# Optimization experiments

Hardware: AMD Instinct MI355X
Metric: run time of the kernel (lower is better)

The kernel has to match this reference:

```python
"""Streaming hybrid encoder trunk: one inference step for two request groups sharing weights.

Each layer: x + W_out( concat_groups( branch_out * silu(gate) ) ) with a single pre-RMSNorm and a
single combined input projection whose columns are partitioned among two parallel head groups:
  group A: differential attention (4 heads, qk head dim 64, value dim 128) with ALiBi and the
           block-causal chunk mask (CHUNK = 64);
  group B: HGRN2 gated linear recurrence (4 heads, 128x128 state per head) in chunkwise form with
           exact per-frame causality.
A final RMSNorm follows the stack.

Inputs:
  x_prompt  (BATCH, SEQ, D_MODEL)            first SEQ frames of BATCH new streams (positions 0..SEQ-1)
  x_sample  (DEC_BATCH, DEC_SEQ, D_MODEL)    next frames of DEC_BATCH running streams
  cache_k   (DEPTH, DEC_BATCH, PAST_LEN, ATTN_HEADS, 2*ATTN_HEAD_DIM)  keys [k1|k2] of the past frames
  cache_v   (DEPTH, DEC_BATCH, PAST_LEN, ATTN_HEADS, 2*ATTN_HEAD_DIM)  values of the past frames
  state_h   (DEPTH, DEC_BATCH, REC_HEADS, REC_KEY_DIM, REC_VAL_DIM)   HGRN2 recurrent state
  weights: norm_g (DEPTH,D_MODEL), w_in (DEPTH,D_MODEL,PROJ_WIDTH), lambda_qk (DEPTH,4,ATTN_HEAD_DIM),
           subln_g (DEPTH,2*ATTN_HEAD_DIM), rec_lb (DEPTH+1,REC_HEADS*REC_KEY_DIM),
           rec_norm_g (DEPTH,REC_VAL_DIM), w_out (DEPTH,D_MIX,D_MODEL), final_g (D_MODEL,)

Output tuple:
  y_prompt        (BATCH, SEQ, D_MODEL)
  y_sample        (DEC_BATCH, DEC_SEQ, D_MODEL)
  new_k_prompt    (DEPTH, BATCH, SEQ, ATTN_HEADS, 2*ATTN_HEAD_DIM)
  new_v_prompt    (DEPTH, BATCH, SEQ, ATTN_HEADS, 2*ATTN_HEAD_DIM)
  new_h_prompt    (DEPTH, BATCH, REC_HEADS, REC_KEY_DIM, REC_VAL_DIM)
  new_k_sample    (DEPTH, DEC_BATCH, DEC_SEQ, ATTN_HEADS, 2*ATTN_HEAD_DIM)
  new_v_sample    (DEPTH, DEC_BATCH, DEC_SEQ, ATTN_HEADS, 2*ATTN_HEAD_DIM)
  new_h_sample    (DEPTH, DEC_BATCH, REC_HEADS, REC_KEY_DIM, REC_VAL_DIM)
"""
import math
import jax
import jax.numpy as jnp
from jax import lax

D_MODEL = 1024
BATCH = 2
SEQ = 16384
DEPTH = 1
DEC_BATCH = 8
DEC_SEQ = 64
PAST_LEN = 1024

CHUNK = 64
ATTN_HEADS = 4
ATTN_HEAD_DIM = D_MODEL // 16
D_ATTN_QK = ATTN_HEADS * 2 * ATTN_HEAD_DIM
D_ATTN = ATTN_HEADS * 2 * ATTN_HEAD_DIM
REC_HEADS = 4
REC_KEY_DIM = D_MODEL // 8
REC_VAL_DIM = D_MODEL // 8
D_REC_K = REC_HEADS * REC_KEY_DIM
D_REC = REC_HEADS * REC_VAL_DIM
D_MIX = D_ATTN + D_REC
SPLIT_SIZES = (D_ATTN_QK, D_ATTN_QK, D_ATTN, D_ATTN, D_REC_K, D_REC_K, D_REC, D_REC)
PROJ_WIDTH = 2 * D_ATTN_QK + 2 * D_ATTN + 2 * D_REC_K + 2 * D_REC
Q_BLOCK = 128
EPS = 1e-6
ATTN_SCALE = ATTN_HEAD_DIM ** -0.5


def _rmsnorm(x, g):
    xf = x.astype(jnp.float32)
    y = xf * lax.rsqrt(jnp.mean(xf * xf, axis=-1, keepdims=True) + EPS)
    return (y * g.astype(jnp.float32)).astype(x.dtype)


def _project(xn, w):
    u = xn @ w
    parts, start = [], 0
    for size in SPLIT_SIZES:
        parts.append(u[..., start:start + size])
        start += size
    return parts


def _attn_heads(qa, ka, va):
    b, s = qa.shape[:2]
    q = qa.reshape(b, s, ATTN_HEADS, 2, ATTN_HEAD_DIM)
    k = ka.reshape(b, s, ATTN_HEADS, 2, ATTN_HEAD_DIM)
    v = va.reshape(b, s, ATTN_HEADS, 2 * ATTN_HEAD_DIM)
    return q, k, v


def _diff_attend(q, k, v, q_pos, k_pos, lam, slopes):
    scores = jnp.einsum('bqhmd,bkhmd->bhmqk', q, k).astype(jnp.float32) * ATTN_SCALE
    dist = jnp.abs(q_pos[:, None] - k_pos[None, :]).astype(jnp.float32)
    bias = -slopes[:, None, None, None] * dist
    visible = (k_pos[None, :] // CHUNK) <= (q_pos[:, None] // CHUNK)
    scores = jnp.where(visible, scores + bias, -jnp.inf)
    p = jax.nn.softmax(scores, axis=-1)
    a = p[:, :, 0] - lam * p[:, :, 1]
    return jnp.einsum('bhqk,bkhe->bqhe', a.astype(v.dtype), v)


def _diff_attn_blocked(q, k, v, lam, slopes):
    b, s = q.shape[:2]
    nblk = s // Q_BLOCK
    qb = jnp.moveaxis(q.reshape(b, nblk, Q_BLOCK, ATTN_HEADS, 2, ATTN_HEAD_DIM), 1, 0)
    k_pos = jnp.arange(s, dtype=jnp.int32)
    q_pos = k_pos.reshape(nblk, Q_BLOCK)

    def one_block(args):
        q_blk, qp = args
        return _diff_attend(q_blk, k, v, qp, k_pos, lam, slopes)

    out = lax.map(one_block, (qb, q_pos))
    return jnp.moveaxis(out, 0, 1).reshape(b, s, ATTN_HEADS, 2 * ATTN_HEAD_DIM)


def _rec_inputs(qr, fr, ir, lb):
    b, s = qr.shape[:2]
    f32 = jnp.float32

    def heads(t, d):
        return jnp.swapaxes(t.reshape(b, s, REC_HEADS, d), 1, 2)

    fpre = fr.astype(f32)
    log_f = jnp.logaddexp(jnp.log(lb), jnp.log1p(-lb) + jax.nn.log_sigmoid(fpre))
    key = (1.0 - lb) * jax.nn.sigmoid(-fpre)
    q = jax.nn.silu(qr.astype(f32))
    return heads(q, REC_KEY_DIM), heads(key, REC_KEY_DIM), heads(log_f, REC_KEY_DIM), heads(ir.astype(f32), REC_VAL_DIM)


def _rec_chunk(state, q, k, log_f, v):
    c = q.shape[2]
    cum = jnp.cumsum(log_f, axis=2)
    causal = jnp.tril(jnp.ones((c, c), dtype=bool))
    diff = cum[:, :, :, None, :] - cum[:, :, None, :, :]
    decay = jnp.exp(jnp.where(causal[None, None, :, :, None], diff, -jnp.inf))
    scores = jnp.einsum('bhtsd,bhsd->bhts', decay * q[:, :, :, None, :], k)
    o = jnp.einsum('bhts,bhsv->bhtv', scores, v) + jnp.einsum('bhtd,bhdv->bhtv', q * jnp.exp(cum), state)
    last = cum[:, :, -1:, :]
    new_state = jnp.exp(last[:, :, 0, :, None]) * state + jnp.einsum('bhsd,bhsv->bhdv', k * jnp.exp(last - cum), v)
    return new_state, o


def _rec_scan(q, k, log_f, v):
    b, h, s, _ = q.shape
    nc = s // CHUNK

    def chunks(t):
        return jnp.moveaxis(t.reshape(b, h, nc, CHUNK, t.shape[-1]), 2, 0)

    s0 = jnp.zeros((b, h, REC_KEY_DIM, REC_VAL_DIM), jnp.float32)

    def step(state, inp):
        return _rec_chunk(state, *inp)

    s_fin, o = lax.scan(step, s0, (chunks(q), chunks(k), chunks(log_f), chunks(v)))
    return s_fin, jnp.moveaxis(o, 0, 2).reshape(b, h, s, REC_VAL_DIM)


def _merge(oa, orec, za, zr, sub_g, rec_g, lam_init, w_out_l):
    b, s = za.shape[:2]
    oa = _rmsnorm(oa, sub_g) * (1.0 - lam_init)
    orec = _rmsnorm(jnp.swapaxes(orec, 1, 2), rec_g)
    mix = jnp.concatenate([
        oa.reshape(b, s, D_ATTN) * jax.nn.silu(za),
        orec.reshape(b, s, D_REC).astype(za.dtype) * jax.nn.silu(zr)], axis=-1)
    return mix @ w_out_l


def setup_inputs(seed: int = 0) -> dict:
    key = jax.random.key(seed)
    ks = jax.random.split(key, 13)
    nrm = jax.random.normal
    f32 = jnp.float32
    return {
        'x_prompt': nrm(ks[0], (BATCH, SEQ, D_MODEL), f32),
        'x_sample': nrm(ks[1], (DEC_BATCH, DEC_SEQ, D_MODEL), f32),
        'cache_k': nrm(ks[2], (DEPTH, DEC_BATCH, PAST_LEN, ATTN_HEADS, 2 * ATTN_HEAD_DIM), f32),
        'cache_v': nrm(ks[3], (DEPTH, DEC_BATCH, PAST_LEN, ATTN_HEADS, 2 * ATTN_HEAD_DIM), f32),
        'state_h': 0.5 * nrm(ks[4], (DEPTH, DEC_BATCH, REC_HEADS, REC_KEY_DIM, REC_VAL_DIM), f32),
        'norm_g': 1.0 + 0.02 * nrm(ks[5], (DEPTH, D_MODEL), f32),
        'w_in': nrm(ks[6], (DEPTH, D_MODEL, PROJ_WIDTH), f32) * D_MODEL ** -0.5,
        'lambda_qk': 0.1 * nrm(ks[7], (DEPTH, 4, ATTN_HEAD_DIM), f32),
        'subln_g': 1.0 + 0.02 * nrm(ks[8], (DEPTH, 2 * ATTN_HEAD_DIM), f32),
        'rec_lb': 0.1 * nrm(ks[9], (DEPTH + 1, D_REC_K), f32),
        'rec_norm_g': 1.0 + 0.02 * nrm(ks[10], (DEPTH, REC_VAL_DIM), f32),
        'w_out': nrm(ks[11], (DEPTH, D_MIX, D_MODEL), f32) * D_MIX ** -0.5,
        'final_g': 1.0 + 0.02 * nrm(ks[12], (D_MODEL,), f32),
    }


def reference(x_prompt, x_sample, cache_k, cache_v, state_h, norm_g, w_in, lambda_qk, subln_g, rec_lb, rec_norm_g, w_out, final_g):
    f32 = jnp.float32
    slopes = jnp.exp2(-8.0 * jnp.arange(1, ATTN_HEADS + 1, dtype=f32) / ATTN_HEADS)
    lb_all = jnp.cumsum(jax.nn.softmax(rec_lb.astype(f32), axis=0), axis=0)
    bp, sp = x_prompt.shape[:2]
    bs, ts = x_sample.shape[:2]
    past = cache_k.shape[2]
    hp, hs = x_prompt, x_sample
    kp_l, vp_l, sp_l, ks_l, vs_l, ss_l = [], [], [], [], [], []
    for l in range(DEPTH):
        lam_init = 0.8 - 0.6 * math.exp(-0.3 * l)
        lq = lambda_qk[l].astype(f32)
        lam = jnp.exp(jnp.sum(lq[0] * lq[1])) - jnp.exp(jnp.sum(lq[2] * lq[3])) + lam_init
        lb = lb_all[l]

        qa, ka, va, za, qr, fr, ir, zr = _project(_rmsnorm(hp, norm_g[l]), w_in[l])
        q, k, v = _attn_heads(qa, ka, va)
        oa = _diff_attn_blocked(q, k, v, lam, slopes)
        rq, rk, rlf, rv = _rec_inputs(qr, fr, ir, lb)
        h_p, orec = _rec_scan(rq, rk, rlf, rv)
        hp = hp + _merge(oa, orec, za, zr, subln_g[l], rec_norm_g[l], lam_init, w_out[l])
        kp_l.append(k.reshape(bp, sp, ATTN_HEADS, 2 * ATTN_HEAD_DIM))
        vp_l.append(v)
        sp_l.append(h_p)

        qa, ka, va, za, qr, fr, ir, zr = _project(_rmsnorm(hs, norm_g[l]), w_in[l])
        q, k, v = _attn_heads(qa, ka, va)
        k_all = jnp.concatenate([cache_k[l].reshape(bs, past, ATTN_HEADS, 2, ATTN_HEAD_DIM).astype(k.dtype), k], axis=1)
        v_all = jnp.concatenate([cache_v[l].astype(v.dtype), v], axis=1)
        q_pos = past + jnp.arange(ts, dtype=jnp.int32)
        k_pos = jnp.arange(past + ts, dtype=jnp.int32)
        oa = _diff_attend(q, k_all, v_all, q_pos, k_pos, lam, slopes)
        rq, rk, rlf, rv = _rec_inputs(qr, fr, ir, lb)
        h_s, orec = _rec_chunk(state_h[l].astype(f32), rq, rk, rlf, rv)
        hs = hs + _merge(oa, orec, za, zr, subln_g[l], rec_norm_g[l], lam_init, w_out[l])
        ks_l.append(k.reshape(bs, ts, ATTN_HEADS, 2 * ATTN_HEAD_DIM))
        vs_l.append(v)
        ss_l.append(h_s)

    y_prompt = _rmsnorm(hp, final_g)
    y_sample = _rmsnorm(hs, final_g)
    new_k_prompt = jnp.stack(kp_l, axis=0)
    new_v_prompt = jnp.stack(vp_l, axis=0)
    new_h_prompt = jnp.stack(sp_l, axis=0)
    new_k_sample = jnp.stack(ks_l, axis=0)
    new_v_sample = jnp.stack(vs_l, axis=0)
    new_h_sample = jnp.stack(ss_l, axis=0)
    return (y_prompt, y_sample, new_k_prompt, new_v_prompt, new_h_prompt, new_k_sample, new_v_sample, new_h_sample)
```

## Files before the change

### kernel.hip

```cpp
#include <hip/hip_runtime.h>
#include <hip/hip_cooperative_groups.h>
#include <cstdio>
namespace cg = cooperative_groups;

#define DI __device__ __forceinline__
typedef unsigned short u16;
using bf16x8 = __attribute__((ext_vector_type(8))) short;
using s16x4  = __attribute__((ext_vector_type(4))) short;
using f32x16 = __attribute__((ext_vector_type(16))) float;
using f32x4  = __attribute__((ext_vector_type(4))) float;
using f32x2  = __attribute__((ext_vector_type(2))) float;
using u32x4  = __attribute__((ext_vector_type(4))) unsigned;
using u32x2  = __attribute__((ext_vector_type(2))) unsigned;
typedef __bf16 bf2_t __attribute__((ext_vector_type(2)));

#define MFMA(a, b, c) __builtin_amdgcn_mfma_f32_32x32x16_bf16((a), (b), (c), 0, 0, 0)

static constexpr int NTOK = 33280;
static constexpr int NPTOK = 32768;
static constexpr int KVROWS = 32768 + 8 * 1088;
static constexpr int NITEM = 2080;
static constexpr size_t OFF_Y = 0;
static constexpr size_t OFF_NKP = 34078720;
static constexpr size_t OFF_NVP = 50855936;
static constexpr size_t OFF_NHP = 67633152;
static constexpr size_t OFF_NKS = 67764224;
static constexpr size_t OFF_NVS = 68026368;
static constexpr size_t OFF_NHS = 68288512;

struct Params {
  const float *x_prompt, *x_sample, *cache_k, *cache_v, *state_h, *norm_g, *w_in, *lambda_qk, *subln_g, *rec_lb, *rec_norm_g, *w_out, *final_g;
  float* out;
  u16 *WinT, *WoutT, *Xn, *Qb, *Kall, *Vall, *Za, *Qr, *Ir, *Zr, *Mix, *SbufT;
  float *Fr, *Abuf, *NQ;
  int* counter;
  int phase_lo, phase_hi, rep_mask, pad_;
};

DI unsigned pack2(float a, float b) { f32x2 v = {a, b}; bf2_t r = __builtin_convertvector(v, bf2_t); return __builtin_bit_cast(unsigned, r); }
DI u16 f2bf(float a) { return (u16)(pack2(a, 0.f) & 0xffffu); }
DI float bflo(unsigned u) { return __uint_as_float(u << 16); }
DI float bfhi(unsigned u) { return __uint_as_float(u & 0xffff0000u); }
DI int crow(int e, int h) { return (e & 3) + 8 * (e >> 2) + 4 * h; }
DI float wave_sum(float v) {
#pragma unroll
  for (int o = 32; o >= 1; o >>= 1) v += __shfl_xor(v, o);
  return v;
}
DI float silu_f(float v) { return v / (1.f + __expf(-v)); }
DI s16x4 tr_read(const char* p) {
  return __builtin_amdgcn_ds_read_tr16_b64_v4i16((__attribute__((address_space(3))) s16x4*)(p));
}
DI bf16x8 tr_frag(const char* p0, int stride4) {
  s16x4 lo = tr_read(p0), hi = tr_read(p0 + stride4);
  return __builtin_shufflevector(lo, hi, 0, 1, 2, 3, 4, 5, 6, 7);
}
DI bf16x8 pack8(const f32x16& x, int s) {
  u32x4 p;
  p[0] = pack2(x[8 * s + 0], x[8 * s + 1]);
  p[1] = pack2(x[8 * s + 2], x[8 * s + 3]);
  p[2] = pack2(x[8 * s + 4], x[8 * s + 5]);
  p[3] = pack2(x[8 * s + 6], x[8 * s + 7]);
  return __builtin_bit_cast(bf16x8, p);
}
DI f32x16 zero16() { f32x16 z; for (int i = 0; i < 16; ++i) z[i] = 0.f; return z; }

DI void phase0(const Params& p, char* smem) {
  const int tid = threadIdx.x, lane = tid & 63, w = tid >> 6;
  constexpr int NT_W1 = 16 * 64, NT_W2 = 16 * 16, NT_ROW = NTOK / 16, NT_CACHE = 1024;
  constexpr int total = NT_W1 + NT_W2 + NT_ROW + NT_CACHE;
  float (*tile)[65] = (float (*)[65])smem;
  if (blockIdx.x == 0 && tid == 0) *p.counter = 0;
  for (int it = blockIdx.x; it < total; it += gridDim.x) {
    if (it < NT_W1 + NT_W2) {
      const float* src; u16* dst; int N, kt, nt;
      if (it < NT_W1) { src = p.w_in; dst = p.WinT; N = 4096; kt = it >> 6; nt = it & 63; }
      else { int j = it - NT_W1; src = p.w_out; dst = p.WoutT; N = 1024; kt = j >> 4; nt = j & 15; }
      const int c = tid & 63, r0 = tid >> 6;
      for (int i = 0; i < 8; ++i) { int r = r0 + 8 * i; tile[r][c] = src[(size_t)(kt * 64 + r) * N + nt * 64 + c]; }
      __syncthreads();
      if (it < NT_W1) {
        for (int i = 0; i < 8; ++i) { int r = r0 + 8 * i; dst[(size_t)(nt * 64 + r) * 1024 + kt * 64 + c] = f2bf(tile[c][r]); }
      } else {
        for (int i = 0; i < 8; ++i) {
          const int r = r0 + 8 * i, n = nt * 64 + r, k = kt * 64 + c;
          dst[((size_t)((n >> 5) * 64 + (k >> 4)) * 64 + ((k >> 3) & 1) * 32 + (n & 31)) * 8 + (k & 7)] = f2bf(tile[c][r]);
        }
      }
      __syncthreads();
    } else if (it < NT_W1 + NT_W2 + NT_ROW) {
      const int row0 = (it - NT_W1 - NT_W2) * 16 + w * 2;
      f32x4 v[2][4]; float ss[2] = {0.f, 0.f};
#pragma unroll
      for (int rr = 0; rr < 2; ++rr) {
        const int row = row0 + rr;
        const float* src = row < NPTOK ? p.x_prompt + (size_t)row * 1024 : p.x_sample + (size_t)(row - NPTOK) * 1024;
#pragma unroll
        for (int i = 0; i < 4; ++i) v[rr][i] = *(const f32x4*)(src + i * 256 + lane * 4);
      }
#pragma unroll
      for (int rr = 0; rr < 2; ++rr) {
#pragma unroll
        for (int i = 0; i < 4; ++i) ss[rr] += v[rr][i][0] * v[rr][i][0] + v[rr][i][1] * v[rr][i][1] + v[rr][i][2] * v[rr][i][2] + v[rr][i][3] * v[rr][i][3];
        ss[rr] = wave_sum(ss[rr]);
      }
#pragma unroll
      for (int rr = 0; rr < 2; ++rr) {
        const float sc = rsqrtf(ss[rr] * (1.f / 1024.f) + 1e-6f);
#pragma unroll
        for (int i = 0; i < 4; ++i) {
          f32x4 g = *(const f32x4*)(p.norm_g + i * 256 + lane * 4);
          u32x2 o; o[0] = pack2(v[rr][i][0] * sc * g[0], v[rr][i][1] * sc * g[1]); o[1] = pack2(v[rr][i][2] * sc * g[2], v[rr][i][3] * sc * g[3]);
          *(u32x2*)(p.Xn + (size_t)(row0 + rr) * 1024 + i * 256 + lane * 4) = o;
        }
      }
    } else {
      const int task0 = (it - NT_W1 - NT_W2 - NT_ROW) * 16 + w * 2;
      f32x4 a[2], b[2];
#pragma unroll
      for (int rr = 0; rr < 2; ++rr) {
        const int task = task0 + rr, which = task >> 13, r8 = task & 8191;
        const float* src = (which ? p.cache_v : p.cache_k) + (size_t)r8 * 512 + lane * 8;
        a[rr] = *(const f32x4*)src; b[rr] = *(const f32x4*)(src + 4);
      }
#pragma unroll
      for (int rr = 0; rr < 2; ++rr) {
        const int task = task0 + rr, which = task >> 13, r8 = task & 8191;
        u16* dst = (which ? p.Vall : p.Kall) + (size_t)(NPTOK + (r8 >> 10) * 1088 + (r8 & 1023)) * 512 + lane * 8;
        u32x4 o; o[0] = pack2(a[rr][0], a[rr][1]); o[1] = pack2(a[rr][2], a[rr][3]); o[2] = pack2(b[rr][0], b[rr][1]); o[3] = pack2(b[rr][2], b[rr][3]);
        *(u32x4*)dst = o;
      }
    }
  }
}

#define G_LOAD(RA, RB, KT_)                                                                                        \
  {                                                                                                                 \
    _Pragma("unroll") for (int i_ = 0; i_ < 4; ++i_) RA[i_] = *(const u32x4*)((ap + (size_t)i_ * 64 * K + (KT_) * 64) + loff); \
    _Pragma("unroll") for (int i_ = 0; i_ < 4; ++i_) RB[i_] = *(const u32x4*)((bp + (size_t)i_ * 64 * K + (KT_) * 64) + loff); \
  }
#define G_WRITE(RA, RB, BUF_)                                                                                      \
  {                                                                                                                 \
    _Pragma("unroll") for (int i_ = 0; i_ < 4; ++i_) *(u32x4*)(wbase + (BUF_) * 73728 + i_ * 64 * 144) = RA[i_];         \
    _Pragma("unroll") for (int i_ = 0; i_ < 4; ++i_) *(u32x4*)(wbase + (BUF_) * 73728 + 36864 + i_ * 64 * 144) = RB[i_]; \
  }
#define G_FRAGS(FA, FB, S_)                                                                                        \
  {                                                                                                                 \
    _Pragma("unroll") for (int i_ = 0; i_ < 4; ++i_) FA[i_] = *(const bf16x8*)(as_ + i_ * 32 * 144 + (S_) * 32);      \
    FB[0] = *(const bf16x8*)(bs_ + (S_) * 32); FB[1] = *(const bf16x8*)(bs_ + 32 * 144 + (S_) * 32);                \
  }
#define G_MFMA8(FA, FB)                                                                                            \
  {                                                                                                                 \
    _Pragma("unroll") for (int i_ = 0; i_ < 4; ++i_) {                                                              \
      acc[i_][0] = MFMA(FA[i_], FB[0], acc[i_][0]);                                                                 \
      acc[i_][1] = MFMA(FA[i_], FB[1], acc[i_][1]);                                                                 \
    }                                                                                                               \
  }
#define G_COMPUTE(BUF_)                                                                                            \
  {                                                                                                                 \
    const char* as_ = smem + (BUF_) * 73728 + (wm * 128 + r) * 144 + h * 16;                                        \
    const char* bs_ = smem + (BUF_) * 73728 + 36864 + (wn * 64 + r) * 144 + h * 16;                                 \
    bf16x8 fa0[4], fb0[2], fa1[4], fb1[2];                                                                          \
    G_FRAGS(fa0, fb0, 0);                                                                                           \
    G_FRAGS(fa1, fb1, 1); __builtin_amdgcn_sched_barrier(0); G_MFMA8(fa0, fb0); __builtin_amdgcn_sched_barrier(0);  \
    G_FRAGS(fa0, fb0, 2); __builtin_amdgcn_sched_barrier(0); G_MFMA8(fa1, fb1); __builtin_amdgcn_sched_barrier(0);  \
    G_FRAGS(fa1, fb1, 3); __builtin_amdgcn_sched_barrier(0); G_MFMA8(fa0, fb0); __builtin_amdgcn_sched_barrier(0);  \
    G_MFMA8(fa1, fb1);                                                                                              \
  }
DI void gemm_preload(const u16* __restrict__ A, const u16* __restrict__ BT, int K, int m0, int n0, int tid, u32x4 (&ra0)[4], u32x4 (&rb0)[4]) {
  const u16* ap = A + (size_t)m0 * K;
  const u16* bp = BT + (size_t)n0 * K;
  const int loff = (tid >> 3) * K + (tid & 7) * 8;
  G_LOAD(ra0, rb0, 0);
}
DI void gemm256(const u16* __restrict__ A, const u16* __restrict__ BT, int K, int m0, int n0, char* smem, int tid, f32x16 (&acc)[4][2],
                u32x4 (&ra0)[4], u32x4 (&rb0)[4]) {
  const int lane = tid & 63, w = tid >> 6, r = lane & 31, h = lane >> 5;
  const int wm = w >> 2, wn = w & 3;
#pragma unroll
  for (int i = 0; i < 4; ++i) { acc[i][0] = zero16(); acc[i][1] = zero16(); }
  const int KT = K >> 6;
  const u16* ap = A + (size_t)m0 * K;
  const u16* bp = BT + (size_t)n0 * K;
  const int loff = (tid >> 3) * K + (tid & 7) * 8;
  char* wbase = smem + (tid >> 3) * 144 + (tid & 7) * 16;
  G_WRITE(ra0, rb0, 0);
  __syncthreads();
  for (int kt = 0; kt < KT; kt += 2) {
    { const int k1 = kt + 1 < KT ? kt + 1 : KT - 1; G_LOAD(ra0, rb0, k1); }
    __builtin_amdgcn_sched_barrier(0);
    G_COMPUTE(0);
    __builtin_amdgcn_sched_barrier(0);
    G_WRITE(ra0, rb0, 1);
    __syncthreads();
    { const int k2 = kt + 2 < KT ? kt + 2 : KT - 1; G_LOAD(ra0, rb0, k2); }
    __builtin_amdgcn_sched_barrier(0);
    G_COMPUTE(1);
    __builtin_amdgcn_sched_barrier(0);
    G_WRITE(ra0, rb0, 0);
    __syncthreads();
  }
}
struct TileMap {
  int MT, NT, C, NG, NST, st, lb, lin;
  bool xcd;
  DI TileMap(int mt_, int nt_) : MT(mt_), NT(nt_) {
    const int nb = gridDim.x >> 3;
    C = nb >> 3;
    xcd = (gridDim.x & 63) == 0 && C > 0 && (NT % C) == 0;
    NG = xcd ? NT / C : 1;
    NST = ((MT + 7) >> 3) * NG;
    st = blockIdx.x & 7; lb = blockIdx.x >> 3; lin = blockIdx.x;
  }
  DI bool next(int& mt, int& nt) {
    if (!xcd) {
      if (lin >= MT * NT) return false;
      mt = lin / NT; nt = lin - mt * NT; lin += gridDim.x; return true;
    }
    while (st < NST) {
      const int mg = st / NG, ng = st - mg * NG;
      mt = mg * 8 + lb / C; nt = ng * C + lb % C;
      st += 8;
      if (mt < MT) return true;
    }
    return false;
  }
};
DI void stage_half(const f32x16 (&acc)[4][2], float* cs, int half, int wm, int wn, int r, int h) {
  if (wm == half) {
#pragma unroll
    for (int i = 0; i < 4; ++i)
#pragma unroll
      for (int j = 0; j < 2; ++j)
#pragma unroll
        for (int e = 0; e < 16; ++e) cs[(i * 32 + crow(e, h)) * 260 + wn * 64 + j * 32 + r] = acc[i][j][e];
  }
}

DI void phase1(const Params& p, char* smem) {
  constexpr int MT = NTOK / 256, NT = 16;
  TileMap tm(MT, NT);
  int mt, nt;
  bool have = tm.next(mt, nt);
  u32x4 pa[4], pb[4];
  if (have) gemm_preload(p.Xn, p.WinT, 1024, mt * 256, nt * 256, threadIdx.x, pa, pb);
  while (have) {
    const int m0 = mt * 256, n0 = nt * 256;
    f32x16 acc[4][2];
    {
      int tg = threadIdx.x;
      asm volatile("" : "+v"(tg));
      gemm256(p.Xn, p.WinT, 1024, m0, n0, smem, tg, acc, pa, pb);
    }
    have = tm.next(mt, nt);
    if (have) {
      int tg = threadIdx.x;
      asm volatile("" : "+v"(tg));
      gemm_preload(p.Xn, p.WinT, 1024, mt * 256, nt * 256, tg, pa, pb);
    }
    int tid = threadIdx.x;
    asm volatile("" : "+v"(tid));
    const int lane = tid & 63, w = tid >> 6, r = lane & 31, h = lane >> 5;
    const int wm = w >> 2, wn = w & 3;
    const int sec = n0 >> 9;
    const bool samp = m0 >= NPTOK;
    float* cs = (float*)smem;
    const int c0 = (tid & 31) * 8, rb = tid >> 5;
    const int csc = (n0 & 511) + c0;
#pragma unroll 1
    for (int half = 0; half < 2; ++half) {
      stage_half(acc, cs, half, wm, wn, r, h);
      __syncthreads();
#pragma unroll 2
      for (int ps = 0; ps < 8; ++ps) {
        const int row = rb + 16 * ps;
        const int t = m0 + half * 128 + row;
        f32x4 va = *(const f32x4*)(cs + row * 260 + c0), vb = *(const f32x4*)(cs + row * 260 + c0 + 4);
        const size_t o512 = (size_t)t * 512 + csc;
        if (sec == 5) { __builtin_nontemporal_store(va, (f32x4*)(p.Fr + o512)); __builtin_nontemporal_store(vb, (f32x4*)(p.Fr + o512 + 4)); }
        else {
          u16* dst;
          if (sec == 0) {
            const float qs = 0.125f * 1.44269504089f;
            va *= qs; vb *= qs; dst = p.Qb + o512;
          } else if (sec == 1 || sec == 2) {
            size_t kvr; float* od;
            if (!samp) { kvr = t; od = p.out + (sec == 1 ? OFF_NKP : OFF_NVP) + o512; }
            else { const int ts = t - NPTOK; kvr = NPTOK + (ts >> 6) * 1088 + 1024 + (ts & 63); od = p.out + (sec == 1 ? OFF_NKS : OFF_NVS) + (size_t)ts * 512 + csc; }
            __builtin_nontemporal_store(va, (f32x4*)od); __builtin_nontemporal_store(vb, (f32x4*)(od + 4));
            dst = (sec == 1 ? p.Kall : p.Vall) + kvr * 512 + csc;
          } else if (sec == 6) { dst = p.Ir + o512; }
          else {
#pragma unroll
            for (int i = 0; i < 4; ++i) { va[i] = silu_f(va[i]); vb[i] = silu_f(vb[i]); }
            dst = (sec == 3 ? p.Za : (sec == 4 ? p.Qr : p.Zr)) + o512;
          }
          u32x4 o; o[0] = pack2(va[0], va[1]); o[1] = pack2(va[2], va[3]); o[2] = pack2(vb[0], vb[1]); o[3] = pack2(vb[2], vb[3]);
          __builtin_nontemporal_store(o, (u32x4*)dst);
        }
      }
      __syncthreads();
    }
  }
}

DI void rec_load(const Params& p, int tid, int I, float (&xv)[32]) {
  const int d = tid & 127, half = tid >> 7;
  const int hd = I & 3, t0 = (I >> 2) * 64;
  const float* fp = p.Fr + (size_t)(t0 + half * 32) * 512 + hd * 128 + d;
#pragma unroll
  for (int i = 0; i < 32; ++i) xv[i] = fp[(size_t)i * 512];
}
DI void rec_pre_x(const Params& p, int tid, int I, float* totS, const float (&xv)[32], float (&cum)[32], float (&key)[32], float& lastv) {
  const int d = tid & 127, half = tid >> 7;
  const int hd = I & 3;
  const float r0 = p.rec_lb[hd * 128 + d], r1 = p.rec_lb[512 + hd * 128 + d];
  const float lb = 1.f / (1.f + __expf(r1 - r0));
  float run = 0.f;
#pragma unroll
  for (int i = 0; i < 32; ++i) {
    float x = xv[i];
    x = fminf(fmaxf(x, -30.f), 30.f);
    const float e = __expf(-x), sg = 1.f / (1.f + e);
    run += __logf(lb + (1.f - lb) * sg);
    cum[i] = run; key[i] = (1.f - lb) * e * sg;
  }
  totS[tid] = run;
  __syncthreads();
  const float tot0 = totS[d], tot1 = totS[128 + d];
  if (half) {
#pragma unroll
    for (int i = 0; i < 32; ++i) cum[i] += tot0;
  }
  lastv = tot0 + tot1;
}
DI void rec_pre(const Params& p, int tid, int I, float* totS, float (&cum)[32], float (&key)[32], float& lastv) {
  float xv[32];
  rec_load(p, tid, I, xv);
  rec_pre_x(p, tid, I, totS, xv, cum, key, lastv);
}

DI void phase2(const Params& p, char* smem0, u16* BbufT) {
  const int hf = threadIdx.x >> 8;
  const int tid = threadIdx.x & 255, lane = tid & 63, w = tid >> 6, r = lane & 31, h = lane >> 5;
  const int q = (lane & 15) >> 2, pp = lane & 3, blk = (lane >> 4) & 1;
  const int d = tid & 127, half = tid >> 7;
  char* smem = smem0 + hf * 65536;
  char* KdI = smem; char* VrI = smem + 17408; float* totS = (float*)(smem + 60000);
  float xv[32];
  rec_load(p, tid, blockIdx.x * 2 + hf < NITEM ? blockIdx.x * 2 + hf : NITEM - 1, xv);
  for (int I = blockIdx.x * 2 + hf; I < NITEM; I += gridDim.x * 2) {
    const int hd = I & 3, t0 = (I >> 2) * 64;
    if (I < 2048) {
      const int token = tid & 63, which = tid >> 6;
      const u16* src = (which < 2 ? p.Qb : p.Kall) + (size_t)(t0 + token) * 512 + hd * 128 + (which & 1) * 64;
      float ss = 0.f;
#pragma unroll
      for (int c = 0; c < 8; ++c) {
        const u32x4 v = *(const u32x4*)(src + c * 8);
#pragma unroll
        for (int i = 0; i < 4; ++i) { const float lo = bflo(v[i]), hi = bfhi(v[i]); ss += lo * lo + hi * hi; }
      }
#pragma unroll
      for (int o = 32; o >= 1; o >>= 1) ss = fmaxf(ss, __shfl_xor(ss, o));
      if (lane == 0) p.NQ[I * 4 + which] = sqrtf(ss);
    }
    float cum[32], key[32], lastv;
    rec_pre_x(p, tid, I, totS, xv, cum, key, lastv);
    {
      const int In = I + gridDim.x * 2;
      rec_load(p, tid, In < NITEM ? In : I, xv);
    }
#pragma unroll
    for (int i = 0; i < 32; ++i) {
      const int t = half * 32 + i;
      *(u16*)(KdI + t * 272 + d * 2) = f2bf(key[i] * __expf(lastv - cum[i]));
    }
#pragma unroll
    for (int i = 0; i < 4; ++i) {
      const int ch = tid + 256 * i, row = ch >> 4, cc = ch & 15;
      *(u32x4*)(VrI + row * 272 + cc * 16) = *(const u32x4*)(p.Ir + (size_t)(t0 + row) * 512 + hd * 128 + cc * 8);
    }
    if (half) p.Abuf[I * 128 + d] = __expf(lastv);
    __syncthreads();
    f32x16 acc[4];
#pragma unroll
    for (int ct = 0; ct < 4; ++ct) acc[ct] = zero16();
#pragma unroll
    for (int ks = 0; ks < 4; ++ks) {
      const int rowoff = (16 * ks + 8 * h + q) * 272 + 32 * blk + 8 * pp;
      bf16x8 a = tr_frag(VrI + rowoff + 64 * w, 4 * 272);
#pragma unroll
      for (int ct = 0; ct < 4; ++ct) {
        bf16x8 b = tr_frag(KdI + rowoff + 64 * ct, 4 * 272);
        acc[ct] = MFMA(a, b, acc[ct]);
      }
    }
    u16* ob = BbufT + (size_t)I * 16384;
#pragma unroll
    for (int ct = 0; ct < 4; ++ct)
#pragma unroll
      for (int e = 0; e < 16; ++e) ob[(32 * w + crow(e, h)) * 128 + 32 * ct + r] = f2bf(acc[ct][e]);
    __syncthreads();
  }
}

DI void phase3(const Params& p, const u16* BbufT) {
  const int tid = threadIdx.x & 255;
  for (int it = blockIdx.x * 2 + (threadIdx.x >> 8); it < 512 + 1024; it += gridDim.x * 2) {
    if (it < 512) {
      const int bh = it >> 6, b = bh >> 2, hd = bh & 3;
      const int e1 = (it & 63) * 256 + tid, v = e1 >> 7, d = e1 & 127;
      float sx = 0.f;
      const size_t eo = (size_t)v * 128 + d;
      const int I0 = (b * 256) * 4 + hd;
      const float* ap = p.Abuf + (size_t)I0 * 128 + d;
      const u16* bp = BbufT + (size_t)I0 * 16384 + eo;
      u16* sp = p.SbufT + (size_t)I0 * 16384 + eo;
      for (int c0 = 0; c0 < 256; c0 += 16) {
        float av[16]; u16 bw[16];
#pragma unroll
        for (int i = 0; i < 16; ++i) { av[i] = ap[(size_t)(c0 + i) * 4 * 128]; bw[i] = bp[(size_t)(c0 + i) * 4 * 16384]; }
#pragma unroll
        for (int i = 0; i < 16; ++i) {
          sp[(size_t)(c0 + i) * 4 * 16384] = f2bf(sx);
          sx = av[i] * sx + bflo(bw[i]);
        }
      }
      p.out[OFF_NHP + (size_t)(b * 4 + hd) * 16384 + d * 128 + v] = sx;
    } else {
      const int j = it - 512;
      const int sh = j >> 5, bs = sh >> 2, hd = sh & 3;
      const int e2 = (j & 31) * 256 + tid, v = e2 >> 6, d2 = (e2 & 63) * 2;
      const int I = (512 + bs) * 4 + hd;
      const float* sh0 = p.state_h + (size_t)(bs * 4 + hd) * 16384;
      float sx = sh0[d2 * 128 + v], sy = sh0[(d2 + 1) * 128 + v];
      const size_t eo = (size_t)v * 128 + d2;
      const f32x2 a = *(const f32x2*)(p.Abuf + I * 128 + d2);
      const unsigned bw = *(const unsigned*)(BbufT + (size_t)I * 16384 + eo);
      *(unsigned*)(p.SbufT + (size_t)I * 16384 + eo) = pack2(sx, sy);
      sx = a[0] * sx + bflo(bw); sy = a[1] * sy + bfhi(bw);
      float* oh = p.out + OFF_NHS + (size_t)(bs * 4 + hd) * 16384;
      oh[d2 * 128 + v] = sx; oh[(d2 + 1) * 128 + v] = sy;
    }
  }
}

DI void r3_item(const Params& p, char* smem, int tid, int I) {
  const int lane = tid & 63, w = tid >> 6, r = lane & 31, h = lane >> 5;
  const int q = (lane & 15) >> 2, pp = lane & 3, blk = (lane >> 4) & 1;
  const int d = tid & 127, half = tid >> 7;
  char* QdI = smem; char* KdI = smem + 17408; char* VrI = smem + 34816;
  float* totS = (float*)(smem + 60000); float* ssS = (float*)(smem + 62048);
  const int hd = I & 3, t0 = (I >> 2) * 64;
  {
    float cum[32], key[32], lastv;
    rec_pre(p, tid, I, totS, cum, key, lastv);
    const u16* qp = p.Qr + (size_t)(t0 + half * 32) * 512 + hd * 128 + d;
#pragma unroll
    for (int i = 0; i < 32; ++i) {
      const int t = half * 32 + i;
      const float qv = bflo(qp[(size_t)i * 512]);
      *(u16*)(QdI + t * 272 + d * 2) = f2bf(qv * __expf(cum[i]));
      *(u16*)(KdI + t * 272 + d * 2) = f2bf(key[i] * __expf(-cum[i]));
    }
  }
#pragma unroll
  for (int i = 0; i < 4; ++i) {
    const int ch = tid + 256 * i, row = ch >> 4, cc = ch & 15;
    *(u32x4*)(VrI + row * 272 + cc * 16) = *(const u32x4*)(p.Ir + (size_t)(t0 + row) * 512 + hd * 128 + cc * 8);
  }
  __syncthreads();
  const int tt = w & 1, vh = w >> 1;
  bf16x8 qf[8];
#pragma unroll
  for (int ks = 0; ks < 8; ++ks) qf[ks] = *(const bf16x8*)(QdI + (32 * tt + r) * 272 + ks * 32 + h * 16);
  f32x16 sc[2]; sc[0] = zero16(); sc[1] = zero16();
#pragma unroll
  for (int ks = 0; ks < 8; ++ks) {
    bf16x8 a0 = *(const bf16x8*)(KdI + r * 272 + ks * 32 + h * 16);
    sc[0] = MFMA(a0, qf[ks], sc[0]);
  }
  if (tt == 1) {
#pragma unroll
    for (int ks = 0; ks < 8; ++ks) {
      bf16x8 a1 = *(const bf16x8*)(KdI + (32 + r) * 272 + ks * 32 + h * 16);
      sc[1] = MFMA(a1, qf[ks], sc[1]);
    }
  }
#pragma unroll
  for (int e = 0; e < 16; ++e) {
    const bool keep = crow(e, h) <= r;
    if (tt == 0) { if (!keep) sc[0][e] = 0.f; }
    else { if (!keep) sc[1][e] = 0.f; }
  }
  bf16x8 pf[4];
  pf[0] = pack8(sc[0], 0); pf[1] = pack8(sc[0], 1); pf[2] = pack8(sc[1], 0); pf[3] = pack8(sc[1], 1);
  f32x16 o[2]; o[0] = zero16(); o[1] = zero16();
  const u16* sp = p.SbufT + (size_t)I * 16384;
#pragma unroll
  for (int vi = 0; vi < 2; ++vi) {
    const int vt = 2 * vh + vi;
#pragma unroll
    for (int k4 = 0; k4 < 4; ++k4) {
      if (k4 < 2 || tt == 1) {
        bf16x8 a = tr_frag(VrI + (16 * k4 + 4 * h + q) * 272 + (32 * vt + 16 * blk) * 2 + 8 * pp, 8 * 272);
        o[vi] = MFMA(a, pf[k4], o[vi]);
      }
    }
#pragma unroll
    for (int ks = 0; ks < 8; ++ks) {
      bf16x8 a = *(const bf16x8*)(sp + (size_t)(32 * vt + r) * 128 + ks * 16 + h * 8);
      o[vi] = MFMA(a, qf[ks], o[vi]);
    }
  }
  float ss = 0.f;
#pragma unroll
  for (int vi = 0; vi < 2; ++vi)
#pragma unroll
    for (int e = 0; e < 16; ++e) ss += o[vi][e] * o[vi][e];
  ss += __shfl_xor(ss, 32);
  if (h == 0) ssS[w * 32 + r] = ss;
  __syncthreads();
  const float tot = ssS[tt * 32 + r] + ssS[(tt + 2) * 32 + r];
  const float rs = rsqrtf(tot * (1.f / 128.f) + 1e-6f);
  const int tok = t0 + 32 * tt + r;
#pragma unroll
  for (int vi = 0; vi < 2; ++vi)
#pragma unroll
    for (int g = 0; g < 4; ++g) {
      const int v = 32 * (2 * vh + vi) + 8 * g + 4 * h;
      const f32x4 gg = *(const f32x4*)(p.rec_norm_g + v);
      const u32x2 z = *(const u32x2*)(p.Zr + (size_t)tok * 512 + hd * 128 + v);
      u32x2 ov;
      ov[0] = pack2(o[vi][4 * g + 0] * rs * gg[0] * bflo(z[0]), o[vi][4 * g + 1] * rs * gg[1] * bfhi(z[0]));
      ov[1] = pack2(o[vi][4 * g + 2] * rs * gg[2] * bflo(z[1]), o[vi][4 * g + 3] * rs * gg[3] * bfhi(z[1]));
      *(u32x2*)(p.Mix + (size_t)tok * 1024 + 512 + hd * 128 + v) = ov;
    }
  __syncthreads();
}

template <bool DIAG>
DI void attn_tile_a(const char* ks, const bf16x8 (&qf)[4], f32x16 (&O)[4], bf16x8 (&pf)[4], float& mrun, float& lsum, float sl2, float qrel,
                    int m, int r, int h2) {
  f32x16 S[2];
#pragma unroll
  for (int st = 0; st < 2; ++st) {
    S[st] = zero16();
#pragma unroll
    for (int s = 0; s < 4; ++s) {
      bf16x8 a = *(const bf16x8*)(ks + (32 * st + r) * 272 + m * 128 + s * 32 + h2 * 16);
      S[st] = MFMA(a, qf[s], S[st]);
    }
  }
  float mx = -1e30f;
#pragma unroll
  for (int st = 0; st < 2; ++st)
#pragma unroll
    for (int e = 0; e < 16; ++e) {
      const float cst = (float)(32 * st + (e & 3) + 8 * (e >> 2));
      float sv;
      if (DIAG) sv = fmaf(-sl2, fabsf(qrel - cst), S[st][e]);
      else sv = fmaf(sl2, cst, S[st][e]);
      S[st][e] = sv; mx = fmaxf(mx, sv);
    }
  const float L = DIAG ? 0.f : -sl2 * qrel;
  mx += L;
  mx = fmaxf(mx, __shfl_xor(mx, 32));
  if (__builtin_amdgcn_ballot_w64(mx > mrun + 6.f) != 0) {
    const float mnew = fmaxf(mrun, mx);
    const float alpha = __builtin_amdgcn_exp2f(mrun - mnew);
    mrun = mnew; lsum *= alpha;
#pragma unroll
    for (int vt = 0; vt < 4; ++vt)
#pragma unroll
      for (int e = 0; e < 16; ++e) O[vt][e] *= alpha;
  }
  const float off = L - mrun;
  float rs = 0.f;
#pragma unroll
  for (int st = 0; st < 2; ++st)
#pragma unroll
    for (int e = 0; e < 16; ++e) { const float pv = __builtin_amdgcn_exp2f(S[st][e] + off); S[st][e] = pv; rs += pv; }
  lsum += rs;
  pf[0] = pack8(S[0], 0); pf[1] = pack8(S[0], 1); pf[2] = pack8(S[1], 0); pf[3] = pack8(S[1], 1);
}
template <bool DIAG>
DI void attn_tile_f(const char* ks, const bf16x8 (&qf)[4], bf16x8 (&pf)[4], float& lsum, float sl2, float qrel, float mref, int m, int r, int h2) {
  f32x16 S[2];
  const float offL = -sl2 * qrel - mref;
#pragma unroll
  for (int st = 0; st < 2; ++st) {
#pragma unroll
    for (int e = 0; e < 16; ++e) {
      const float cst = (float)(32 * st + (e & 3) + 8 * (e >> 2));
      S[st][e] = DIAG ? (-sl2 * fabsf(qrel - cst) - mref) : fmaf(sl2, cst, offL);
    }
#pragma unroll
    for (int s = 0; s < 4; ++s) {
      bf16x8 a = *(const bf16x8*)(ks + (32 * st + r) * 272 + m * 128 + s * 32 + h2 * 16);
      S[st] = MFMA(a, qf[s], S[st]);
    }
  }
  float rs = 0.f;
#pragma unroll
  for (int st = 0; st < 2; ++st)
#pragma unroll
    for (int e = 0; e < 16; ++e) { const float pv = __builtin_amdgcn_exp2f(S[st][e]); S[st][e] = pv; rs += pv; }
  lsum += rs;
  pf[0] = pack8(S[0], 0); pf[1] = pack8(S[0], 1); pf[2] = pack8(S[1], 0); pf[3] = pack8(S[1], 1);
}
DI void attn_tile_b(const char* vs, const bf16x8 (&pf)[4], f32x16 (&O)[4], int h2, int q, int pp, int blk) {
  const char* vb = vs + (4 * h2 + q) * 320 + 32 * blk + 8 * pp;
  bf16x8 a0[4], a1[4];
#pragma unroll
  for (int vt = 0; vt < 4; ++vt) a0[vt] = tr_frag(vb + 64 * vt, 8 * 320);
  __builtin_amdgcn_sched_barrier(0);
#pragma unroll
  for (int vt = 0; vt < 4; ++vt) a1[vt] = tr_frag(vb + 16 * 320 + 64 * vt, 8 * 320);
#pragma unroll
  for (int vt = 0; vt < 4; ++vt) O[vt] = MFMA(a0[vt], pf[0], O[vt]);
  __builtin_amdgcn_sched_barrier(0);
#pragma unroll
  for (int vt = 0; vt < 4; ++vt) a0[vt] = tr_frag(vb + 32 * 320 + 64 * vt, 8 * 320);
#pragma unroll
  for (int vt = 0; vt < 4; ++vt) O[vt] = MFMA(a1[vt], pf[1], O[vt]);
  __builtin_amdgcn_sched_barrier(0);
#pragma unroll
  for (int vt = 0; vt < 4; ++vt) a1[vt] = tr_frag(vb + 48 * 320 + 64 * vt, 8 * 320);
#pragma unroll
  for (int vt = 0; vt < 4; ++vt) O[vt] = MFMA(a0[vt], pf[2], O[vt]);
  __builtin_amdgcn_sched_barrier(0);
#pragma unroll
  for (int vt = 0; vt < 4; ++vt) O[vt] = MFMA(a1[vt], pf[3], O[vt]);
}

DI void attn_item(const Params& p, char* smem, int tid, int tq0, int qpos0, int kvbase, int ntb, int hd, float lam, bool can_skip, int nq) {
  const int lane = tid & 63, w = tid >> 6, r = lane & 31, h2 = lane >> 5;
  const int q = (lane & 15) >> 2, pp = lane & 3, blk = (lane >> 4) & 1;
  const int qg = w & 3, m = w >> 2, ch = qg >> 1;
  const bool wact = qg < nq;
  const float sl2 = exp2f(-2.f * (float)(hd + 1)) * 1.44269504089f;
  const int qtok = tq0 + 32 * qg + r;
  const float qposf = (float)(qpos0 + 32 * qg + r);
  const int ntw = can_skip ? ntb - 1 + ch : ntb;
  int kt0w = 0, kt0b = 0;
  bool fast = false; float kn_w = 0.f;
  if (can_skip) {
    const int I0 = (tq0 >> 6) * 4 + hd;
    const int crk = kvbase >> 6;
    fast = true; kt0b = ntb;
#pragma unroll
    for (int mm = 0; mm < 2; ++mm) {
      float KN = 0.f;
      for (int c = lane; c < ntb; c += 64) KN = fmaxf(KN, p.NQ[((crk + c) * 4 + hd) * 4 + 2 + mm]);
#pragma unroll
      for (int o = 32; o >= 1; o >>= 1) KN = fmaxf(KN, __shfl_xor(KN, o));
#pragma unroll
      for (int cc = 0; cc < 2; ++cc) {
        const float QN = p.NQ[(I0 + 4 * cc) * 4 + mm];
        const float D = (2.02f * QN * KN + 66.f) / sl2;
        const float f = ((float)(qpos0 + 64 * cc - 63) - D) * (1.f / 64.f);
        const int k0 = f < 0.f ? 0 : (int)f + 1;
        kt0b = k0 < kt0b ? k0 : kt0b;
        fast = fast && (2.02f * QN * KN < 60.f);
        if (mm == m && cc == ch) { kt0w = k0; kn_w = KN; }
      }
    }
  }
  bf16x8 qf[4];
  if (wact) {
#pragma unroll
    for (int s = 0; s < 4; ++s) qf[s] = *(const bf16x8*)(p.Qb + (size_t)qtok * 512 + hd * 128 + m * 64 + 16 * s + 8 * h2);
  } else {
#pragma unroll
    for (int s = 0; s < 4; ++s) qf[s] = (bf16x8){0, 0, 0, 0, 0, 0, 0, 0};
  }
  float mref = 0.f;
  if (fast) {
    float qq = 0.f;
#pragma unroll
    for (int s = 0; s < 4; ++s) {
      const u32x4 u = __builtin_bit_cast(u32x4, qf[s]);
#pragma unroll
      for (int i = 0; i < 4; ++i) { const float lo = bflo(u[i]), hi = bfhi(u[i]); qq += lo * lo + hi * hi; }
    }
    qq += __shfl_xor(qq, 32);
    mref = sqrtf(qq) * kn_w * 1.01f + 0.5f;
  }
  f32x16 O[4];
#pragma unroll
  for (int vt = 0; vt < 4; ++vt) O[vt] = zero16();
  float mrun = -1e30f, lsum = 0.f;
  u32x4 rk[2], rv[2];
  const int lrow = tid >> 4, lcc = tid & 15;
  const size_t gofs = (size_t)(kvbase + lrow) * 512 + hd * 128 + lcc * 8;
  const u16* kp = p.Kall + gofs;
  const u16* vp = p.Vall + gofs;
  char* kw = smem + lrow * 272 + lcc * 16;
  char* vw = smem + 17408 + lrow * 320 + lcc * 16;
  const int nit = ntb - kt0b;
  {
    const size_t go = (size_t)(fast ? kt0b : ntb - 1) * 64 * 512;
#pragma unroll
    for (int i = 0; i < 2; ++i) { rk[i] = *(const u32x4*)(kp + go + (size_t)i * 32 * 512); rv[i] = *(const u32x4*)(vp + go + (size_t)i * 32 * 512); }
#pragma unroll
    for (int i = 0; i < 2; ++i) { *(u32x4*)(kw + i * 32 * 272) = rk[i]; *(u32x4*)(vw + i * 32 * 320) = rv[i]; }
    const int k1 = fast ? (kt0b + 1 < ntb ? kt0b + 1 : ntb - 1) : (ntb - 2 > kt0b ? ntb - 2 : kt0b);
    const size_t g1 = (size_t)k1 * 64 * 512;
#pragma unroll
    for (int i = 0; i < 2; ++i) { rk[i] = *(const u32x4*)(kp + g1 + (size_t)i * 32 * 512); rv[i] = *(const u32x4*)(vp + g1 + (size_t)i * 32 * 512); }
  }
  __syncthreads();
  if (fast) {
    for (int it = 0; it < nit; ++it) {
      const int kt = kt0b + it;
      const bool active = wact && kt >= kt0w && kt < ntw;
      const char* ks = smem + (it & 1) * 37888;
      char* wb = kw + ((it + 1) & 1) * 37888;
      char* wbv = vw + ((it + 1) & 1) * 37888;
#pragma unroll
      for (int i = 0; i < 2; ++i) { *(u32x4*)(wb + i * 32 * 272) = rk[i]; *(u32x4*)(wbv + i * 32 * 320) = rv[i]; }
      {
        const int k2 = kt + 2 < ntb ? kt + 2 : ntb - 1;
        const size_t g2 = (size_t)k2 * 64 * 512;
#pragma unroll
        for (int i = 0; i < 2; ++i) { rk[i] = *(const u32x4*)(kp + g2 + (size_t)i * 32 * 512); rv[i] = *(const u32x4*)(vp + g2 + (size_t)i * 32 * 512); }
      }
      __builtin_amdgcn_sched_barrier(0);
      if (active) {
        bf16x8 pf[4];
        const float qrel = qposf - (float)(kt * 64 + 4 * h2);
        if (kt == ntw - 1) attn_tile_f<true>(ks, qf, pf, lsum, sl2, qrel, mref, m, r, h2);
        else attn_tile_f<false>(ks, qf, pf, lsum, sl2, qrel, mref, m, r, h2);
        attn_tile_b(ks + 17408, pf, O, h2, q, pp, blk);
      }
      __syncthreads();
    }
  } else {
    for (int it = 0; it < nit; ++it) {
      const int kt = ntb - 1 - it;
      const bool active = wact && kt >= kt0w && kt < ntw;
      const char* ks = smem + (it & 1) * 37888;
      char* wb = kw + ((it + 1) & 1) * 37888;
      char* wbv = vw + ((it + 1) & 1) * 37888;
#pragma unroll
      for (int i = 0; i < 2; ++i) { *(u32x4*)(wb + i * 32 * 272) = rk[i]; *(u32x4*)(wbv + i * 32 * 320) = rv[i]; }
      {
        const int k2 = kt - 2 > kt0b ? kt - 2 : kt0b;
        const size_t g2 = (size_t)k2 * 64 * 512;
#pragma unroll
        for (int i = 0; i < 2; ++i) { rk[i] = *(const u32x4*)(kp + g2 + (size_t)i * 32 * 512); rv[i] = *(const u32x4*)(vp + g2 + (size_t)i * 32 * 512); }
      }
      __builtin_amdgcn_sched_barrier(0);
      if (active) {
        bf16x8 pf[4];
        const float qrel = qposf - (float)(kt * 64 + 4 * h2);
        if (kt == ntw - 1) attn_tile_a<true>(ks, qf, O, pf, mrun, lsum, sl2, qrel, m, r, h2);
        else attn_tile_a<false>(ks, qf, O, pf, mrun, lsum, sl2, qrel, m, r, h2);
        attn_tile_b(ks + 17408, pf, O, h2, q, pp, blk);
      }
      __syncthreads();
    }
  }
  const float lt = lsum + __shfl_xor(lsum, 32);
  const float inv = wact ? 1.f / lt : 0.f;
  float* exch = (float*)smem + qg * 4096 + lane;
  if (m == 1) {
#pragma unroll
    for (int vt = 0; vt < 4; ++vt)
#pragma unroll
      for (int e = 0; e < 16; ++e) exch[(vt * 16 + e) * 64] = O[vt][e] * inv;
  }
  __syncthreads();
  if (m == 0 && wact) {
    float ss = 0.f;
#pragma unroll
    for (int vt = 0; vt < 4; ++vt)
#pragma unroll
      for (int e = 0; e < 16; ++e) { const float ov = O[vt][e] * inv - lam * exch[(vt * 16 + e) * 64]; O[vt][e] = ov; ss += ov * ov; }
    ss += __shfl_xor(ss, 32);
    const float rsn = rsqrtf(ss * (1.f / 128.f) + 1e-6f) * 0.8f;
#pragma unroll
    for (int vt = 0; vt < 4; ++vt)
#pragma unroll
      for (int g = 0; g < 4; ++g) {
        const int v = 32 * vt + 8 * g + 4 * h2;
        const f32x4 gg = *(const f32x4*)(p.subln_g + v);
        const u32x2 z = *(const u32x2*)(p.Za + (size_t)qtok * 512 + hd * 128 + v);
        u32x2 ov;
        ov[0] = pack2(O[vt][4 * g + 0] * rsn * gg[0] * bflo(z[0]), O[vt][4 * g + 1] * rsn * gg[1] * bfhi(z[0]));
        ov[1] = pack2(O[vt][4 * g + 2] * rsn * gg[2] * bflo(z[1]), O[vt][4 * g + 3] * rsn * gg[3] * bfhi(z[1]));
        *(u32x2*)(p.Mix + (size_t)qtok * 1024 + hd * 128 + v) = ov;
      }
  }
  __syncthreads();
}

DI void phase4(const Params& p, char* smem) {
  const int tid = threadIdx.x, lane = tid & 63;
  float lam;
  {
    const float a = p.lambda_qk[lane] * p.lambda_qk[64 + lane];
    const float b = p.lambda_qk[128 + lane] * p.lambda_qk[192 + lane];
    lam = __expf(wave_sum(a)) - __expf(wave_sum(b)) + 0.2f;
  }
  int* sitem = (int*)(smem + 153584);
  constexpr int NPA = 1024, NSA = 32, TOTAL = NPA + NSA + NITEM / 2;
  for (;;) {
    if (tid == 0) *sitem = atomicAdd(p.counter, 1);
    __syncthreads();
    const int item = *sitem;
    __syncthreads();
    if (item >= TOTAL) break;
    int tid_o = tid;
    asm volatile("" : "+v"(tid_o));
    if (item < NPA + NSA) {
      int tq0, qpos0, kvbase, ntb, hd, nq; bool can_skip;
      if (item < NPA) {
        const int qb = 127 - ((item & 255) >> 1), b = item & 1;
        hd = 3 - (item >> 8); tq0 = b * 16384 + qb * 128; qpos0 = qb * 128; kvbase = b * 16384; ntb = 2 * qb + 2; can_skip = true; nq = 4;
      } else {
        const int it = item - NPA, bs = it >> 2;
        hd = it & 3; tq0 = NPTOK + bs * 64; qpos0 = 1024; kvbase = NPTOK + bs * 1088; ntb = 17; can_skip = false; nq = 2;
      }
      attn_item(p, smem, tid_o, tq0, qpos0, kvbase, ntb, hd, lam, can_skip, nq);
    } else {
      const int hf = tid_o >> 8;
      r3_item(p, smem + hf * 65536, tid_o & 255, (item - NPA - NSA) * 2 + hf);
    }
  }
}

DI void phase5(const Params& p, char* smem) {
  float* wsum = (float*)(smem + 132096);
  for (int strip = blockIdx.x; strip < NTOK / 64; strip += gridDim.x) {
    int tid = threadIdx.x;
    asm volatile("" : "+v"(tid));
    const int lane = tid & 63, w = tid >> 6, r = lane & 31, h = lane >> 5;
    const int m0 = strip * 64;
    {
      const u16* gb = p.Mix + (size_t)m0 * 1024;
      const int loff = (tid >> 7) * 1024 + (tid & 127) * 8;
      char* lw = smem + (tid >> 7) * 2064 + (tid & 127) * 16;
#pragma unroll
      for (int i = 0; i < 16; ++i)
        *(u32x4*)(lw + i * 4 * 2064) = __builtin_nontemporal_load((const u32x4*)((gb + i * 4096) + loff));
    }
    f32x16 acc[2][4];
#pragma unroll
    for (int i = 0; i < 2; ++i)
#pragma unroll
      for (int j = 0; j < 4; ++j) acc[i][j] = zero16();
    const u16* bp = p.WoutT + (size_t)(w * 4) * 64 * 512 + lane * 8;
    bf16x8 b[4][4];
#pragma unroll
    for (int u = 0; u < 3; ++u)
#pragma unroll
      for (int j = 0; j < 4; ++j) b[u][j] = *(const bf16x8*)(bp + (size_t)(j * 64 + u) * 512);
    __syncthreads();
    const char* ap = smem + r * 2064 + h * 16;
    for (int ks0 = 0; ks0 < 64; ks0 += 4) {
#pragma unroll
      for (int u = 0; u < 4; ++u) {
        const int ks = ks0 + u;
        {
          const int kn = ks + 3 < 64 ? ks + 3 : 63;
#pragma unroll
          for (int j = 0; j < 4; ++j) b[(u + 3) & 3][j] = *(const bf16x8*)(bp + (size_t)(j * 64 + kn) * 512);
        }
        const bf16x8 a0 = *(const bf16x8*)(ap + ks * 32), a1 = *(const bf16x8*)(ap + 32 * 2064 + ks * 32);
#pragma unroll
        for (int j = 0; j < 4; ++j) { acc[0][j] = MFMA(a0, b[u][j], acc[0][j]); acc[1][j] = MFMA(a1, b[u][j], acc[1][j]); }
        __builtin_amdgcn_sched_barrier(0);
      }
    }
    const float* xs_u = (m0 < NPTOK ? p.x_prompt : p.x_sample - (size_t)NPTOK * 1024) + (size_t)m0 * 1024;
    const int lane_off = h * 4096 + w * 128 + r;
#pragma unroll
    for (int i = 0; i < 2; ++i) {
      float ps[16];
#pragma unroll
      for (int e = 0; e < 16; ++e) ps[e] = 0.f;
#pragma unroll
      for (int j = 0; j < 4; ++j) {
#pragma unroll
        for (int e = 0; e < 16; ++e) {
          const float hv = acc[i][j][e] + __builtin_nontemporal_load((xs_u + (i * 32 + (e & 3) + 8 * (e >> 2)) * 1024 + j * 32) + lane_off);
          acc[i][j][e] = hv; ps[e] += hv * hv;
        }
        __builtin_amdgcn_sched_barrier(0);
      }
#pragma unroll
      for (int e = 0; e < 16; ++e) {
#pragma unroll
        for (int o = 16; o >= 1; o >>= 1) ps[e] += __shfl_xor(ps[e], o);
      }
      if (r == 0) {
#pragma unroll
        for (int e = 0; e < 16; ++e) wsum[w * 64 + i * 32 + crow(e, h)] = ps[e];
      }
      __builtin_amdgcn_sched_barrier(0);
    }
    __syncthreads();
    float* yo_u = p.out + OFF_Y + (size_t)m0 * 1024;
#pragma unroll
    for (int i = 0; i < 2; ++i) {
      float sc[16];
#pragma unroll
      for (int e = 0; e < 16; ++e) {
        const int rw = i * 32 + crow(e, h);
        float t = 0.f;
#pragma unroll
        for (int k = 0; k < 8; ++k) t += wsum[k * 64 + rw];
        sc[e] = rsqrtf(t * (1.f / 1024.f) + 1e-6f);
      }
#pragma unroll
      for (int j = 0; j < 4; ++j) {
        const float g = (p.final_g + j * 32)[w * 128 + r];
#pragma unroll
        for (int e = 0; e < 16; ++e)
          __builtin_nontemporal_store(acc[i][j][e] * sc[e] * g, (yo_u + (i * 32 + (e & 3) + 8 * (e >> 2)) * 1024 + j * 32) + lane_off);
        __builtin_amdgcn_sched_barrier(0);
      }
    }
    __syncthreads();
  }
}

__global__ void __launch_bounds__(512, 2) fwd_megakernel(Params p) {
  __shared__ __attribute__((aligned(16))) char smem[153600];
  cg::grid_group grid = cg::this_grid();
  float* scratch_out = p.out + OFF_Y;
  const int lo = p.phase_lo, hi = p.phase_hi;
  if (lo <= 0 && hi >= 0) phase0(p, smem);
  if (lo <= 0 && hi >= 1) grid.sync();
  if (lo <= 1 && hi >= 1) phase1(p, smem);
  if (lo <= 1 && hi >= 2) grid.sync();
  if (lo <= 2 && hi >= 2) phase2(p, smem, (u16*)scratch_out);
  if (lo <= 2 && hi >= 3) grid.sync();
  if (lo <= 3 && hi >= 3) phase3(p, (const u16*)scratch_out);
  if (lo <= 3 && hi >= 4) grid.sync();
  if (lo <= 4 && hi >= 4) phase4(p, smem);
  if (lo <= 4 && hi >= 5) grid.sync();
  if (lo <= 5 && hi >= 5) phase5(p, smem);
}

extern "C" void kernel_launch(void* const* d_in, const int* in_sizes, int n_in, void* d_out, int out_size, void* d_ws, size_t ws_size,
                              hipStream_t stream) {
  static int grid_blocks = 0;
  if (!grid_blocks) {
    int dev = 0, cus = 0, per_cu = 0;
    hipGetDevice(&dev);
    hipDeviceGetAttribute(&cus, hipDeviceAttributeMultiprocessorCount, dev);
    hipOccupancyMaxActiveBlocksPerMultiprocessor(&per_cu, fwd_megakernel, 512, 0);
    if (per_cu > 1) per_cu = 1;
    if (per_cu < 1) per_cu = 1;
    grid_blocks = cus * per_cu;
  }
  Params p{};
  p.x_prompt = (const float*)d_in[0]; p.x_sample = (const float*)d_in[1]; p.cache_k = (const float*)d_in[2]; p.cache_v = (const float*)d_in[3];
  p.state_h = (const float*)d_in[4]; p.norm_g = (const float*)d_in[5]; p.w_in = (const float*)d_in[6]; p.lambda_qk = (const float*)d_in[7];
  p.subln_g = (const float*)d_in[8]; p.rec_lb = (const float*)d_in[9]; p.rec_norm_g = (const float*)d_in[10]; p.w_out = (const float*)d_in[11];
  p.final_g = (const float*)d_in[12];
  p.out = (float*)d_out;
  char* ws = (char*)d_ws; size_t off = 0;
  auto take = [&](size_t bytes) { char* r = ws + off; off += (bytes + 255) & ~(size_t)255; return r; };
  p.WinT = (u16*)take((size_t)4096 * 1024 * 2);
  p.WoutT = (u16*)take((size_t)1024 * 1024 * 2);
  p.Xn = (u16*)take((size_t)NTOK * 1024 * 2);
  p.SbufT = p.Xn;
  p.Qb = (u16*)take((size_t)NTOK * 512 * 2);
  p.Kall = (u16*)take((size_t)KVROWS * 512 * 2);
  p.Vall = (u16*)take((size_t)KVROWS * 512 * 2);
  p.Za = (u16*)take((size_t)NTOK * 512 * 2);
  p.Qr = (u16*)take((size_t)NTOK * 512 * 2);
  p.Ir = (u16*)take((size_t)NTOK * 512 * 2);
  p.Zr = (u16*)take((size_t)NTOK * 512 * 2);
  p.Mix = (u16*)take((size_t)NTOK * 1024 * 2);
  p.Fr = (float*)take((size_t)NTOK * 512 * 4);
  p.Abuf = (float*)take((size_t)NITEM * 128 * 4);
  p.NQ = (float*)take((size_t)NITEM * 4 * 4);
  p.counter = (int*)take(256);
  p.phase_lo = 0; p.phase_hi = 6; p.rep_mask = 0; p.pad_ = 0;
  if (off > ws_size) { fprintf(stderr, "workspace too small: need %zu have %zu\n", off, ws_size); return; }
  void* args[] = {&p};
  hipError_t e = hipLaunchCooperativeKernel((void*)fwd_megakernel, dim3(grid_blocks), dim3(512), args, 0, stream);
  if (e != hipSuccess) fprintf(stderr, "cooperative launch failed: %s (grid %d)\n", hipGetErrorString(e), grid_blocks);
}
```

Baseline: 1.439 ms.

## Schedule input-projection GEMM tiles per XCD with atomic work-stealing queues

Replaces the static tile map in the input projection GEMM phase with dynamic scheduling. Each block reads its XCD id from a hardware register and pulls tiles from a per-XCD atomic counter, so each XCD works through 32x... patches of 8x4 tiles that share A and B panels in its L2, and it steals from other XCDs' queues once its own is empty. This aims to improve L2 locality and load balance. In exchange it adds an atomic and two block barriers per tile, and it depends on the counters being zeroed in phase0 before phase1 runs.

```diff
diff --git a/kernel.hip b/kernel.hip
--- a/kernel.hip
+++ b/kernel.hip
@@ -70,7 +70,7 @@
   constexpr int NT_W1 = 16 * 64, NT_W2 = 16 * 16, NT_ROW = NTOK / 16, NT_CACHE = 1024;
   constexpr int total = NT_W1 + NT_W2 + NT_ROW + NT_CACHE;
   float (*tile)[65] = (float (*)[65])smem;
-  if (blockIdx.x == 0 && tid == 0) *p.counter = 0;
+  if (blockIdx.x == 0 && tid < 16) p.counter[tid] = 0;
   for (int it = blockIdx.x; it < total; it += gridDim.x) {
     if (it < NT_W1 + NT_W2) {
       const float* src; u16* dst; int N, kt, nt;
@@ -237,11 +237,33 @@
   }
 }
 
+struct XcdTiles {
+  int q, tried;
+  DI XcdTiles() { q = (int)(__builtin_amdgcn_s_getreg((3 << 11) | 20) & 7u); tried = 0; }
+  DI bool next(const Params& p, int* sl, int& mt, int& nt) {
+    for (;;) {
+      if (threadIdx.x == 0) *sl = atomicAdd(p.counter + 8 + q, 1);
+      __syncthreads();
+      const int t = *sl;
+      __syncthreads();
+      const int npatch = (68 - q + 7) >> 3;
+      if (t < npatch * 32) {
+        const int patch = q + 8 * (t >> 5), inner = t & 31;
+        mt = (patch >> 2) * 8 + (inner >> 2); nt = (patch & 3) * 4 + (inner & 3);
+        if (mt < NTOK / 256) return true;
+      } else {
+        q = (q + 1) & 7;
+        if (++tried == 8) return false;
+      }
+    }
+  }
+};
 DI void phase1(const Params& p, char* smem) {
   constexpr int MT = NTOK / 256, NT = 16;
-  TileMap tm(MT, NT);
+  XcdTiles tm;
+  int* sl = (int*)(smem + 153584);
   int mt, nt;
-  bool have = tm.next(mt, nt);
+  bool have = tm.next(p, sl, mt, nt);
   u32x4 pa[4], pb[4];
   if (have) gemm_preload(p.Xn, p.WinT, 1024, mt * 256, nt * 256, threadIdx.x, pa, pb);
   while (have) {
@@ -252,7 +274,7 @@
       asm volatile("" : "+v"(tg));
       gemm256(p.Xn, p.WinT, 1024, m0, n0, smem, tg, acc, pa, pb);
     }
-    have = tm.next(mt, nt);
+    have = tm.next(p, sl, mt, nt);
     if (have) {
       int tg = threadIdx.x;
       asm volatile("" : "+v"(tg));
```

After: 1.420 ms. No clear change (-1.3%).
